# Performance work log

Measured on AMD Instinct MI355X. Metric: run time of the kernel, lower is better.

Reference implementation:

```python
"""Two-layer hybrid streaming-encoder trunk (chunk-causal, CHUNK = 64 frames).

Each layer (pre-norm, plain residual adds):
  h = RMSNorm(x); one combined input projection P = h @ W_in, columns partitioned into
    A: chunked banded softmax attention (own chunk + 8 previous chunks), clipped relative-position bias per head
    B: HGRN2 gated linear recurrence with state expansion and per-layer forget-gate lower bound (chunkwise form)
    C: multi-head latent attention (low-rank compressed q / kv, decoupled rotary key), block-causal over chunks
    G: three per-channel sigmoid gate logits (one D_MODEL-wide gate per branch)
  x += W_out( sum_n sigmoid(G_n) * (y_n @ W_br[n]) )
  x += W2 relu(W1 RMSNorm(x))^2
Final RMSNorm.
Inputs: x (BATCH, SEQ, D_MODEL) float32, positions (BATCH, SEQ) int32 absolute frame indices,
per-layer weights stacked on a leading DEPTH axis. Output: (BATCH, SEQ, D_MODEL).
"""
import jax, jax.numpy as jnp
from jax import lax

D_MODEL = 1024
BATCH = 4
SEQ = 8192
DEPTH = 2

CHUNK = 64
EPS = 1e-6

A_HEADS = 8
A_HEAD_DIM = 64
A_WIDTH = A_HEADS * A_HEAD_DIM
A_LEFT_CHUNKS = 8
A_MAX_REL = 128

B_HEADS = 8
B_KEY_DIM = 64
B_VAL_DIM = 64
B_KWIDTH = B_HEADS * B_KEY_DIM
B_VWIDTH = B_HEADS * B_VAL_DIM

C_HEADS = 8
C_Q_RANK = 256
C_KV_RANK = 128
C_NOPE = 64
C_ROPE = 32
C_V = 64
C_WIDTH = C_HEADS * C_V
C_QBLOCK = 128
ROPE_BASE = 10000.0

N_BRANCH = 3
BRANCH_WIDTH = 512
D_FF = 4 * D_MODEL

IN_SPLIT_SIZES = (A_WIDTH, A_WIDTH, A_WIDTH,
                  B_KWIDTH, B_KWIDTH, B_VWIDTH, B_VWIDTH,
                  C_Q_RANK, C_KV_RANK, C_ROPE,
                  N_BRANCH * D_MODEL)
IN_COLS = sum(IN_SPLIT_SIZES)


def rmsnorm(x, g):
    x32 = x.astype(jnp.float32)
    y = x32 * lax.rsqrt(jnp.mean(jnp.square(x32), axis=-1, keepdims=True) + EPS)
    return (y * g.astype(jnp.float32)).astype(x.dtype)


def rope(x, cos, sin):
    x1, x2 = jnp.split(x.astype(jnp.float32), 2, axis=-1)
    return jnp.concatenate([x1 * cos - x2 * sin, x2 * cos + x1 * sin], axis=-1).astype(x.dtype)


def chunked_relpos_attention(q, k, v, rel_table):
    bsz, seq, heads, dh = q.shape
    n_chunks = seq // CHUNK
    pad = A_LEFT_CHUNKS * CHUNK
    band = pad + CHUNK
    k_pad = jnp.pad(k, ((0, 0), (pad, 0), (0, 0), (0, 0)))
    v_pad = jnp.pad(v, ((0, 0), (pad, 0), (0, 0), (0, 0)))
    qi = jnp.arange(CHUNK)[:, None]
    kj = jnp.arange(band)[None, :]
    rel = jnp.clip(qi + pad - kj, -A_MAX_REL, A_MAX_REL) + A_MAX_REL
    bias = rel_table.astype(jnp.float32)[:, rel]
    q_chunks = q.reshape(bsz, n_chunks, CHUNK, heads, dh).transpose(1, 0, 2, 3, 4)
    scale = dh ** -0.5

    def one_chunk(args):
        c, q_blk = args
        k_band = lax.dynamic_slice_in_dim(k_pad, c * CHUNK, band, axis=1)
        v_band = lax.dynamic_slice_in_dim(v_pad, c * CHUNK, band, axis=1)
        s = jnp.einsum('bqhd,bkhd->bhqk', q_blk, k_band).astype(jnp.float32) * scale + bias
        valid = kj >= pad - c * CHUNK
        s = jnp.where(valid[None, None], s, -jnp.inf)
        p = jax.nn.softmax(s, axis=-1).astype(v.dtype)
        return jnp.einsum('bhqk,bkhd->bqhd', p, v_band)

    out = lax.map(one_chunk, (jnp.arange(n_chunks), q_chunks))
    return out.transpose(1, 0, 2, 3, 4).reshape(bsz, seq, heads * dh)


def hgrn2_recurrence(q, f_logit, i_val, g, lower_bound, norm_g):
    bsz, seq, _ = q.shape
    n_chunks = seq // CHUNK
    f32 = jnp.float32

    def to_chunks(t, d):
        return t.astype(f32).reshape(bsz, n_chunks, CHUNK, B_HEADS, d).transpose(1, 0, 3, 2, 4)

    z = to_chunks(f_logit, B_KEY_DIM)
    lb = lower_bound.reshape(1, B_HEADS, 1, B_KEY_DIM)
    log_f = jnp.logaddexp(jnp.log(lb), jnp.log1p(-lb) + jax.nn.log_sigmoid(z))
    k = (1.0 - lb) * jax.nn.sigmoid(-z)
    qc = jax.nn.silu(to_chunks(q, B_KEY_DIM))
    vc = to_chunks(i_val, B_VAL_DIM)
    causal = jnp.tril(jnp.ones((CHUNK, CHUNK), dtype=bool))[None, None, :, :, None]

    def step(state, blk):
        q_b, k_b, lf_b, v_b = blk
        cum = jnp.cumsum(lf_b, axis=2)
        diff = cum[:, :, :, None, :] - cum[:, :, None, :, :]
        decay = jnp.exp(jnp.where(causal, diff, -jnp.inf))
        scores = jnp.einsum('bhid,bhjd,bhijd->bhij', q_b, k_b, decay)
        o = (jnp.einsum('bhij,bhjv->bhiv', scores, v_b)
             + jnp.einsum('bhid,bhdv->bhiv', q_b * jnp.exp(cum), state))
        last = cum[:, :, -1:, :]
        state = (jnp.exp(last[:, :, 0, :])[..., None] * state
                 + jnp.einsum('bhjd,bhjv->bhdv', k_b * jnp.exp(last - cum), v_b))
        return state, o

    s0 = jnp.zeros((bsz, B_HEADS, B_KEY_DIM, B_VAL_DIM), f32)
    _, o = lax.scan(step, s0, (qc, k, log_f, vc))
    o = o.transpose(1, 0, 3, 2, 4).reshape(bsz, seq, B_HEADS, B_VAL_DIM)
    o = rmsnorm(o, norm_g) * jax.nn.silu(g.astype(f32).reshape(bsz, seq, B_HEADS, B_VAL_DIM))
    return o.reshape(bsz, seq, B_VWIDTH).astype(q.dtype)


def mla_attention(c_q, c_kv, k_rope_raw, positions, q_norm_g, kv_norm_g, w_uq, w_ukv):
    bsz, seq, _ = c_q.shape
    q = (rmsnorm(c_q, q_norm_g) @ w_uq).reshape(bsz, seq, C_HEADS, C_NOPE + C_ROPE)
    kv = (rmsnorm(c_kv, kv_norm_g) @ w_ukv).reshape(bsz, seq, C_HEADS, C_NOPE + C_V)
    q_nope, q_rope = q[..., :C_NOPE], q[..., C_NOPE:]
    k_nope, v = kv[..., :C_NOPE], kv[..., C_NOPE:]
    inv_freq = ROPE_BASE ** (-jnp.arange(0, C_ROPE, 2, dtype=jnp.float32) / C_ROPE)
    ang = positions.astype(jnp.float32)[..., None] * inv_freq
    cos, sin = jnp.cos(ang)[:, :, None, :], jnp.sin(ang)[:, :, None, :]
    q_rope = rope(q_rope, cos, sin)
    k_rope = rope(k_rope_raw[:, :, None, :], cos, sin)[:, :, 0, :]
    n_blocks = seq // C_QBLOCK

    def blocks(t):
        return t.reshape(bsz, n_blocks, C_QBLOCK, C_HEADS, t.shape[-1]).transpose(1, 0, 2, 3, 4)

    key_chunk = jnp.arange(seq) // CHUNK
    scale = (C_NOPE + C_ROPE) ** -0.5

    def one_block(args):
        blk, qn, qr = args
        s = (jnp.einsum('bqhd,bkhd->bhqk', qn, k_nope)
             + jnp.einsum('bqhr,bkr->bhqk', qr, k_rope)).astype(jnp.float32) * scale
        q_chunk = (blk * C_QBLOCK + jnp.arange(C_QBLOCK)) // CHUNK
        mask = key_chunk[None, :] <= q_chunk[:, None]
        s = jnp.where(mask[None, None], s, -jnp.inf)
        p = jax.nn.softmax(s, axis=-1).astype(v.dtype)
        return jnp.einsum('bhqk,bkhd->bqhd', p, v)

    out = lax.map(one_block, (jnp.arange(n_blocks), blocks(q_nope), blocks(q_rope)))
    return out.transpose(1, 0, 2, 3, 4).reshape(bsz, seq, C_WIDTH)


def setup_inputs(seed: int = 0) -> dict:
    key = jax.random.key(seed)
    ks = jax.random.split(key, 20)
    f32 = jnp.float32

    def nrm(k, shape, fan_in):
        return jax.random.normal(k, shape, f32) * (fan_in ** -0.5)

    def gain(k, shape):
        return 1.0 + 0.05 * jax.random.normal(k, shape, f32)

    x = jax.random.normal(ks[0], (BATCH, SEQ, D_MODEL), f32)
    offset = jax.random.randint(ks[1], (BATCH, 1), 0, 4096, dtype=jnp.int32)
    positions = offset + jnp.arange(SEQ, dtype=jnp.int32)[None, :]
    return {
        'x': x,
        'positions': positions,
        'norm_mix_g': gain(ks[2], (DEPTH, D_MODEL)),
        'w_in': nrm(ks[3], (DEPTH, D_MODEL, IN_COLS), D_MODEL),
        'rel_bias': 0.2 * jax.random.normal(ks[4], (DEPTH, A_HEADS, 2 * A_MAX_REL + 1), f32),
        'hgrn_lb_logits': jax.random.normal(ks[5], (DEPTH, B_KWIDTH), f32),
        'hgrn_norm_g': gain(ks[6], (DEPTH, B_VAL_DIM)),
        'mla_q_norm_g': gain(ks[7], (DEPTH, C_Q_RANK)),
        'mla_kv_norm_g': gain(ks[8], (DEPTH, C_KV_RANK)),
        'mla_w_uq': nrm(ks[9], (DEPTH, C_Q_RANK, C_HEADS * (C_NOPE + C_ROPE)), C_Q_RANK),
        'mla_w_ukv': nrm(ks[10], (DEPTH, C_KV_RANK, C_HEADS * (C_NOPE + C_V)), C_KV_RANK),
        'w_branch': nrm(ks[11], (DEPTH, N_BRANCH, BRANCH_WIDTH, D_MODEL), BRANCH_WIDTH),
        'w_out': nrm(ks[12], (DEPTH, D_MODEL, D_MODEL), D_MODEL),
        'norm_ffn_g': gain(ks[13], (DEPTH, D_MODEL)),
        'w_ff1': nrm(ks[14], (DEPTH, D_MODEL, D_FF), D_MODEL),
        'w_ff2': nrm(ks[15], (DEPTH, D_FF, D_MODEL), D_FF),
        'final_norm_g': gain(ks[16], (D_MODEL,)),
    }


def reference(x, positions, norm_mix_g, w_in, rel_bias, hgrn_lb_logits, hgrn_norm_g,
              mla_q_norm_g, mla_kv_norm_g, mla_w_uq, mla_w_ukv, w_branch, w_out,
              norm_ffn_g, w_ff1, w_ff2, final_norm_g):
    bsz, seq, _ = x.shape
    p_lb = jax.nn.softmax(hgrn_lb_logits.astype(jnp.float32), axis=0)
    lb_all = jnp.cumsum(p_lb, axis=0)
    lb_all = lb_all - lb_all[0:1]

    for l in range(DEPTH):
        h = rmsnorm(x, norm_mix_g[l])
        proj = h @ w_in[l]
        parts = []
        start = 0
        for size in IN_SPLIT_SIZES:
            parts.append(proj[..., start:start + size])
            start += size
        a_q, a_k, a_v, b_q, b_f, b_i, b_g, c_q, c_kv, c_kr, gate_logits = parts

        y_a = chunked_relpos_attention(
            a_q.reshape(bsz, seq, A_HEADS, A_HEAD_DIM),
            a_k.reshape(bsz, seq, A_HEADS, A_HEAD_DIM),
            a_v.reshape(bsz, seq, A_HEADS, A_HEAD_DIM),
            rel_bias[l])
        y_b = hgrn2_recurrence(b_q, b_f, b_i, b_g, lb_all[l], hgrn_norm_g[l])
        y_c = mla_attention(c_q, c_kv, c_kr, positions, mla_q_norm_g[l], mla_kv_norm_g[l],
                            mla_w_uq[l], mla_w_ukv[l])

        branches = jnp.stack([y_a.astype(h.dtype), y_b.astype(h.dtype), y_c.astype(h.dtype)], axis=2)
        up = jnp.einsum('bsnw,nwd->bsnd', branches, w_branch[l])
        gates = jax.nn.sigmoid(gate_logits.reshape(bsz, seq, N_BRANCH, D_MODEL))
        merged = jnp.sum(gates * up, axis=2)
        x = x + merged @ w_out[l]

        h2 = rmsnorm(x, norm_ffn_g[l])
        x = x + jnp.square(jax.nn.relu(h2 @ w_ff1[l])) @ w_ff2[l]

    return rmsnorm(x, final_norm_g)
```

## Files before the change

### kernel.hip

```cpp
#include <hip/hip_runtime.h>
#include <hip/hip_cooperative_groups.h>
#include <cstdio>
#include <cstdint>
namespace cg = cooperative_groups;

#define LAS __attribute__((address_space(3)))
typedef unsigned short bf16_t;
typedef short bf16x8 __attribute__((ext_vector_type(8)));
typedef float f32x4 __attribute__((ext_vector_type(4)));
typedef float f32x16 __attribute__((ext_vector_type(16)));
typedef unsigned u32x4 __attribute__((ext_vector_type(4)));
typedef unsigned u32x2 __attribute__((ext_vector_type(2)));
typedef float f32x2_t __attribute__((ext_vector_type(2)));
typedef __bf16 bf16x2_t __attribute__((ext_vector_type(2)));

__device__ __forceinline__ unsigned pk2(float lo, float hi) { f32x2_t v = {lo, hi}; bf16x2_t b = __builtin_convertvector(v, bf16x2_t); return __builtin_bit_cast(unsigned, b); }
__device__ __forceinline__ bf16_t f2bf(float f) { return (bf16_t)(pk2(f, 0.f) & 0xffffu); }
__device__ __forceinline__ float bflo(unsigned w) { return __uint_as_float(w << 16); }
__device__ __forceinline__ float bfhi(unsigned w) { return __uint_as_float(w & 0xffff0000u); }
__device__ __forceinline__ float ex2(float x) { return __builtin_amdgcn_exp2f(x); }
__device__ __forceinline__ float sigm(float x) { return __builtin_amdgcn_rcpf(1.0f + ex2(-1.4426950408889634f * x)); }
__device__ __forceinline__ int crow(int r, int hi) { return (r & 3) + 8 * (r >> 2) + 4 * hi; }
__device__ __forceinline__ float shx(float v, int mask, int lane) { return __int_as_float(__builtin_amdgcn_ds_bpermute((lane ^ mask) << 2, __float_as_int(v))); }
__device__ __forceinline__ float wave_sum(float v, int lane) {
// ... 179 lines not shown
#undef PG8_WAIT_L
#undef PG8_BAR
#undef PG8_SCHED
}
}

constexpr int DM = 1024, SEQ = 8192, MTOT = 32768, MH = 16384, NIN = 7168, FF = 4096;
constexpr float EPS = 1e-6f, LOG2E = 1.4426950408889634f;
constexpr int LDS_BYTES = 147456;
constexpr size_t MiB = 1u << 20;
constexpr size_t WS_CTL = 0;
constexpr size_t WS_W = 1 * MiB, W_LAYER = 36 * MiB;
constexpr size_t WO_IN = 0, WO_QK = 14 * MiB, WO_V = 15 * MiB, WO_BR = 16 * MiB, WO_OUT = 19 * MiB, WO_F1 = 21 * MiB, WO_F2 = 29 * MiB;
constexpr size_t W_LAYER_REAL = 37 * MiB;
constexpr size_t WS_DL = 75 * MiB;
constexpr size_t WS_XN = 80 * MiB;
constexpr size_t WS_CAT = 112 * MiB;
constexpr size_t WS_KR = 124 * MiB;
constexpr size_t WS_CS = 125 * MiB;
constexpr size_t WS_P = 144 * MiB;
constexpr size_t WS_G = 272 * MiB;
constexpr size_t WS_Q = 368 * MiB;
constexpr size_t WS_KN = 392 * MiB;
constexpr size_t WS_VT = 408 * MiB;
constexpr size_t WS_Y = 424 * MiB;
constexpr size_t WS_MG = 472 * MiB;
constexpr size_t WS_H = 144 * MiB;
static_assert(WS_W + 2 * W_LAYER_REAL <= WS_XN, "weights fit");

#define OPAQUE_TID(t) int t = threadIdx.x; asm volatile("" : "+v"(t))
__device__ __forceinline__ void norm_rows_bf16(const float* x, const float* g, bf16_t* dst, int rows, int NGW) {
    OPAQUE_TID(tid_); const int lane = tid_ & 63, gw = blockIdx.x * 8 + __builtin_amdgcn_readfirstlane(tid_ >> 6);
    for (int m = gw; m < rows; m += NGW) {
        const f32x4* xr = (const f32x4*)(x + (size_t)m * DM) + lane;
        f32x4 v[4]; float s = 0.f;
#pragma unroll
        for (int j = 0; j < 4; ++j) { v[j] = xr[64 * j]; s += (v[j].x * v[j].x + v[j].y * v[j].y) + (v[j].z * v[j].z + v[j].w * v[j].w); }
        const float r = 1.0f / sqrtf(wave_sum(s, lane) * (1.0f / DM) + EPS);
        unsigned long long* o8 = (unsigned long long*)(dst + (size_t)m * DM) + lane;
#pragma unroll
        for (int j = 0; j < 4; ++j) { const f32x4 gg = ((const f32x4*)g)[lane + 64 * j];
            o8[64 * j] = (unsigned long long)pk2(v[j].x * r * gg.x, v[j].y * r * gg.y) | ((unsigned long long)pk2(v[j].z * r * gg.z, v[j].w * r * gg.w) << 32); }
    }
}
__device__ __forceinline__ void norm_rows_f32_inplace(float* x, const float* g, int rows, int NGW) {
    OPAQUE_TID(tid_); const int lane = tid_ & 63, gw = blockIdx.x * 8 + __builtin_amdgcn_readfirstlane(tid_ >> 6);
    for (int m = gw; m < rows; m += NGW) {
        f32x4* xr = (f32x4*)(x + (size_t)m * DM) + lane;
        f32x4 v[4]; float s = 0.f;
#pragma unroll
        for (int j = 0; j < 4; ++j) { v[j] = xr[64 * j]; s += (v[j].x * v[j].x + v[j].y * v[j].y) + (v[j].z * v[j].z + v[j].w * v[j].w); }
        const float r = 1.0f / sqrtf(wave_sum(s, lane) * (1.0f / DM) + EPS);
#pragma unroll
        for (int j = 0; j < 4; ++j) { const f32x4 gg = ((const f32x4*)g)[lane + 64 * j]; xr[64 * j] = v[j] * r * gg; }
    }
}
__device__ __forceinline__ void mla_prep(const bf16_t* P, const int* pos, const float* gq, const float* gkv, bf16_t* cat, bf16_t* kr, float* cs, int NGW) {
    OPAQUE_TID(tid_); const int lane = tid_ & 63, gw = blockIdx.x * 8 + __builtin_amdgcn_readfirstlane(tid_ >> 6);
    for (int m = gw; m < MH; m += NGW) {
        const bf16_t* prow = P + (size_t)m * 4096 + 3584;
        { const u32x2 w = *(const u32x2*)(prow + 4 * lane);
          const float a = bflo(w.x), b = bfhi(w.x), c = bflo(w.y), d = bfhi(w.y);
          const float r = 1.0f / sqrtf(wave_sum((a * a + b * b) + (c * c + d * d), lane) * (1.0f / 256.0f) + EPS);
          const f32x4 gg = ((const f32x4*)gq)[lane];
          u32x2 o; o.x = pk2(a * r * gg.x, b * r * gg.y); o.y = pk2(c * r * gg.z, d * r * gg.w);
          *(u32x2*)(cat + (size_t)m * 384 + 4 * lane) = o; }
        { const unsigned w = *(const unsigned*)(prow + 256 + 2 * lane);
          const float a = bflo(w), b = bfhi(w);
          const float r = 1.0f / sqrtf(wave_sum(a * a + b * b, lane) * (1.0f / 128.0f) + EPS);
          *(unsigned*)(cat + (size_t)m * 384 + 256 + 2 * lane) = pk2(a * r * gkv[2 * lane], b * r * gkv[2 * lane + 1]); }
        if (lane < 16) {
            const float x1 = __uint_as_float((unsigned)prow[384 + lane] << 16), x2 = __uint_as_float((unsigned)prow[400 + lane] << 16);
            const float invf = exp2f(-(float)lane * 0.83048202372184059f);
            double fr = (double)pos[m] * (double)invf * 0.15915494309189535;
            fr -= rint(fr);
            const float c = __builtin_amdgcn_cosf((float)fr), s = __builtin_amdgcn_sinf((float)fr);
            cs[(size_t)m * 32 + lane] = c; cs[(size_t)m * 32 + 16 + lane] = s;
            kr[(size_t)m * 32 + lane] = f2bf(x1 * c - x2 * s); kr[(size_t)m * 32 + 16 + lane] = f2bf(x2 * c + x1 * s);
        }
    }
}

constexpr int VP = 72;
template <int ND0, int KP>
__device__ __forceinline__ void qk_tile(const LAS unsigned char* Ks, const bf16x8 (&qf)[ND0], f32x16& p0, f32x16& p1, int r32, int hi) {
#pragma unroll
    for (int r = 0; r < 16; ++r) { p0[r] = 0.f; p1[r] = 0.f; }
#pragma unroll
    for (int d0 = 0; d0 < ND0; ++d0) {
        const bf16x8 a0 = *(const LAS bf16x8*)(Ks + r32 * (KP * 2) + (16 * d0 + 8 * hi) * 2);
        const bf16x8 a1 = *(const LAS bf16x8*)(Ks + (r32 + 32) * (KP * 2) + (16 * d0 + 8 * hi) * 2);
        p0 = MFMA32(a0, qf[d0], p0); p1 = MFMA32(a1, qf[d0], p1);
    }
}
__device__ __forceinline__ void softmax_pv(f32x16& p0, f32x16& p1, f32x16 (&o)[2], float& m_run, float& l_run, const LAS unsigned char* Vts, LAS float* sc, int r32, int hi) {
    float mx = fmaxf(p0[0], p1[0]);
#pragma unroll
    for (int r = 1; r < 16; ++r) mx = fmaxf(mx, fmaxf(p0[r], p1[r]));
    mx = fmaxf(mx, shx(mx, 32, r32 + 32 * hi));
    const float mn = fmaxf(m_run, mx);
    const float alpha = ex2(m_run - mn);
    m_run = mn;
    float s = 0.f;
#pragma unroll
    for (int r = 0; r < 16; ++r) { p0[r] = ex2(p0[r] - mn); p1[r] = ex2(p1[r] - mn); s += p0[r] + p1[r]; }
    l_run = l_run * alpha + s;
    if (hi == 0) sc[r32] = alpha;
    LDS_WAIT();
#pragma unroll
    for (int g4 = 0; g4 < 4; ++g4) { const f32x4 a = *(const LAS f32x4*)(sc + 8 * g4 + 4 * hi);
#pragma unroll
        for (int e = 0; e < 4; ++e) { o[0][4 * g4 + e] *= a[e]; o[1][4 * g4 + e] *= a[e]; } }
    LDS_WAIT();
#pragma unroll
    for (int ks = 0; ks < 4; ++ks) {
        u32x4 pw;
        if (ks == 0) pw = (u32x4){pk2(p0[0], p0[1]), pk2(p0[2], p0[3]), pk2(p0[4], p0[5]), pk2(p0[6], p0[7])};
        else if (ks == 1) pw = (u32x4){pk2(p0[8], p0[9]), pk2(p0[10], p0[11]), pk2(p0[12], p0[13]), pk2(p0[14], p0[15])};
        else if (ks == 2) pw = (u32x4){pk2(p1[0], p1[1]), pk2(p1[2], p1[3]), pk2(p1[4], p1[5]), pk2(p1[6], p1[7])};
        else pw = (u32x4){pk2(p1[8], p1[9]), pk2(p1[10], p1[11]), pk2(p1[12], p1[13]), pk2(p1[14], p1[15])};
        const bf16x8 pa = __builtin_bit_cast(bf16x8, pw);
        const int kvb = 16 * (ks & 1) + 32 * (ks >> 1);
#pragma unroll
        for (int db = 0; db < 2; ++db) {
            const LAS unsigned char* vp = Vts + (32 * db + r32) * (VP * 2) + (kvb + 4 * hi) * 2;
            const u32x2 lo = *(const LAS u32x2*)vp, h2 = *(const LAS u32x2*)(vp + 16);
            const u32x4 vw = (u32x4){lo.x, lo.y, h2.x, h2.y};
            o[db] = MFMA32(pa, __builtin_bit_cast(bf16x8, vw), o[db]);
        }
    }
}
__device__ __forceinline__ void attn_finish(f32x16 (&o)[2], float l_run, bf16_t* y, size_t row0, int ldy, int col0, LAS float* sc, int r32, int hi) {
    const float lt = l_run + shx(l_run, 32, r32 + 32 * hi);
    if (hi == 0) sc[r32] = 1.0f / lt;
    LDS_WAIT();
#pragma unroll
    for (int g4 = 0; g4 < 4; ++g4) { const f32x4 a = *(const LAS f32x4*)(sc + 8 * g4 + 4 * hi);
#pragma unroll
        for (int e = 0; e < 4; ++e) { const int r = 4 * g4 + e; bf16_t* yp = y + (row0 + crow(r, hi)) * ldy + col0 + r32;
            yp[0] = f2bf(o[0][r] * a[e]); yp[32] = f2bf(o[1][r] * a[e]); } }
    LDS_WAIT();
}

__device__ __forceinline__ void mla_unit(const bf16_t* Q, const bf16_t* KN, const bf16_t* KR, const bf16_t* VT, const float* CS, bf16_t* Y, int bl, int h, int qb, LAS unsigned char* lds) {
    OPAQUE_TID(tid);
    constexpr int KP = 104, KBUF = 64 * KP * 2, VBUF = 64 * VP * 2, OFF_V = 2 * KBUF, OFF_SC = OFF_V + 2 * VBUF;
    const int lane = tid & 63, w = __builtin_amdgcn_readfirstlane(tid >> 6), r32 = lane & 31, hi = lane >> 5;
    const size_t rb = (size_t)bl * SEQ;
    LAS float* sc = (LAS float*)(lds + OFF_SC) + w * 32;
    const float QS = 0.10206207261596577f * LOG2E;
    bf16x8 qf[6];
    { const size_t qrow = rb + (size_t)qb * 256 + 32 * w + r32;
      const bf16_t* qp = Q + qrow * 768 + h * 96;
#pragma unroll
      for (int d0 = 0; d0 < 4; ++d0) { const u32x4 raw = *(const u32x4*)(qp + 16 * d0 + 8 * hi);
          u32x4 t; t.x = pk2(bflo(raw.x) * QS, bfhi(raw.x) * QS); t.y = pk2(bflo(raw.y) * QS, bfhi(raw.y) * QS); t.z = pk2(bflo(raw.z) * QS, bfhi(raw.z) * QS); t.w = pk2(bflo(raw.w) * QS, bfhi(raw.w) * QS);
          qf[d0] = __builtin_bit_cast(bf16x8, t); }
      const u32x4 r1 = *(const u32x4*)(qp + 64 + 8 * hi), r2 = *(const u32x4*)(qp + 80 + 8 * hi);
      const f32x4 c0 = *(const f32x4*)(CS + qrow * 32 + 8 * hi), c1 = *(const f32x4*)(CS + qrow * 32 + 8 * hi + 4);
      const f32x4 s0 = *(const f32x4*)(CS + qrow * 32 + 16 + 8 * hi), s1 = *(const f32x4*)(CS + qrow * 32 + 16 + 8 * hi + 4);
      const float x1[8] = {bflo(r1.x), bfhi(r1.x), bflo(r1.y), bfhi(r1.y), bflo(r1.z), bfhi(r1.z), bflo(r1.w), bfhi(r1.w)};
      const float x2[8] = {bflo(r2.x), bfhi(r2.x), bflo(r2.y), bfhi(r2.y), bflo(r2.z), bfhi(r2.z), bflo(r2.w), bfhi(r2.w)};
      const float cc[8] = {c0.x, c0.y, c0.z, c0.w, c1.x, c1.y, c1.z, c1.w}, ss[8] = {s0.x, s0.y, s0.z, s0.w, s1.x, s1.y, s1.z, s1.w};
      float o1[8], o2[8];
#pragma unroll
      for (int i = 0; i < 8; ++i) { o1[i] = (x1[i] * cc[i] - x2[i] * ss[i]) * QS; o2[i] = (x2[i] * cc[i] + x1[i] * ss[i]) * QS; }
      u32x4 t1 = (u32x4){pk2(o1[0], o1[1]), pk2(o1[2], o1[3]), pk2(o1[4], o1[5]), pk2(o1[6], o1[7])}, t2 = (u32x4){pk2(o2[0], o2[1]), pk2(o2[2], o2[3]), pk2(o2[4], o2[5]), pk2(o2[6], o2[7])};
      qf[4] = __builtin_bit_cast(bf16x8, t1); qf[5] = __builtin_bit_cast(bf16x8, t2); }
    const int T = 4 * qb + 4, tmax = 4 * qb + (w >> 1);
    const int krow = tid >> 3, kch = tid & 7;
    const int rrow = (tid & 255) >> 2, rch = tid & 3;
    const bf16_t* knp = KN + (rb + krow) * 512 + h * 64 + 8 * kch;
    const bf16_t* krp = KR + (rb + rrow) * 32 + 8 * rch;
    const bf16_t* vtp = VT + (size_t)(h * 64 + krow) * MH + rb + 8 * kch;
    u32x4 gk, gr = (u32x4){0u, 0u, 0u, 0u}, gv;
#define MLA_LOAD(t) do { gk = *(const u32x4*)(knp + (size_t)(t) * 64 * 512); if (tid < 256) gr = *(const u32x4*)(krp + (size_t)(t) * 64 * 32); gv = *(const u32x4*)(vtp + (size_t)(t) * 64); } while (0)
#define MLA_STORE(b) do { *(LAS u32x4*)(lds + (b) * KBUF + krow * (KP * 2) + kch * 16) = gk; if (tid < 256) *(LAS u32x4*)(lds + (b) * KBUF + rrow * (KP * 2) + 128 + rch * 16) = gr; \
        *(LAS u32x4*)(lds + OFF_V + (b) * VBUF + krow * (VP * 2) + kch * 16) = gv; } while (0)
    f32x16 o[2];
#pragma unroll
    for (int r = 0; r < 16; ++r) { o[0][r] = 0.f; o[1][r] = 0.f; }
    float m_run = -INFINITY, l_run = 0.f;
    MLA_LOAD(0); MLA_STORE(0);
    __syncthreads();
    for (int t = 0; t < T; ++t) {
        if (t + 1 < T) MLA_LOAD(t + 1);
        if (t <= tmax) {
            f32x16 p0, p1;
            qk_tile<6, KP>(lds + (t & 1) * KBUF, qf, p0, p1, r32, hi);
            softmax_pv(p0, p1, o, m_run, l_run, lds + OFF_V + (t & 1) * VBUF, sc, r32, hi);
        }
        if (t + 1 < T) MLA_STORE((t + 1) & 1);
        __syncthreads();
    }
#undef MLA_LOAD
#undef MLA_STORE
    attn_finish(o, l_run, Y, rb + (size_t)qb * 256 + 32 * w, 1536, 1024 + h * 64, sc, r32, hi);
    __syncthreads();
}

__device__ __forceinline__ void bandattn_unit(const bf16_t* P, const float* relb  , bf16_t* Y, int bl, int h, int grp, LAS unsigned char* lds) {
    OPAQUE_TID(tid);
    constexpr int KP = 72, KBUF = 64 * KP * 2, VBUF = 64 * VP * 2, OFF_V = 2 * KBUF, OFF_SC = OFF_V + 2 * VBUF, OFF_TB = OFF_SC + 8 * 128;
    const int lane = tid & 63, w = __builtin_amdgcn_readfirstlane(tid >> 6), r32 = lane & 31, hi = lane >> 5;
    const size_t rb = (size_t)bl * SEQ;
    LAS float* sc = (LAS float*)(lds + OFF_SC) + w * 32;
    LAS float* tb = (LAS float*)(lds + OFF_TB);
    if (tid < 257) tb[tid] = relb[tid] * LOG2E;
    const float QS = 0.125f * LOG2E;
    bf16x8 qf[4];
    { const size_t qrow = rb + (size_t)grp * 256 + 32 * w + r32;
      const bf16_t* qp = P + qrow * 4096 + h * 64;
#pragma unroll
      for (int d0 = 0; d0 < 4; ++d0) { const u32x4 raw = *(const u32x4*)(qp + 16 * d0 + 8 * hi);
          u32x4 t; t.x = pk2(bflo(raw.x) * QS, bfhi(raw.x) * QS); t.y = pk2(bflo(raw.y) * QS, bfhi(raw.y) * QS); t.z = pk2(bflo(raw.z) * QS, bfhi(raw.z) * QS); t.w = pk2(bflo(raw.w) * QS, bfhi(raw.w) * QS);
          qf[d0] = __builtin_bit_cast(bf16x8, t); } }
    const int c = 4 * grp + (w >> 1);
    const int kc0 = (4 * grp - 8) > 0 ? (4 * grp - 8) : 0, kc1 = 4 * grp + 3;
    const int krow = tid >> 3, kch = tid & 7;
    const int vkv = tid & 63, vch = tid >> 6;
    const bf16_t* kp = P + (rb + krow) * 4096 + 512 + h * 64 + 8 * kch;
    const bf16_t* vp = P + (rb + vkv) * 4096 + 1024 + h * 64 + 8 * vch;
    u32x4 gk, gv;
#define BA_LOAD(kc) do { gk = *(const u32x4*)(kp + (size_t)(kc) * 64 * 4096); gv = *(const u32x4*)(vp + (size_t)(kc) * 64 * 4096); } while (0)
#define BA_STORE(b) do { *(LAS u32x4*)(lds + (b) * KBUF + krow * (KP * 2) + kch * 16) = gk; \
        LAS bf16_t* vd = (LAS bf16_t*)(lds + OFF_V + (b) * VBUF) + (8 * vch) * VP + vkv; \
        vd[0 * VP] = (bf16_t)(gv.x & 0xffffu); vd[1 * VP] = (bf16_t)(gv.x >> 16); vd[2 * VP] = (bf16_t)(gv.y & 0xffffu); vd[3 * VP] = (bf16_t)(gv.y >> 16); \
        vd[4 * VP] = (bf16_t)(gv.z & 0xffffu); vd[5 * VP] = (bf16_t)(gv.z >> 16); vd[6 * VP] = (bf16_t)(gv.w & 0xffffu); vd[7 * VP] = (bf16_t)(gv.w >> 16); } while (0)
    f32x16 o[2];
#pragma unroll
    for (int r = 0; r < 16; ++r) { o[0][r] = 0.f; o[1][r] = 0.f; }
    float m_run = -INFINITY, l_run = 0.f;
    BA_LOAD(kc0); BA_STORE(0);
    __syncthreads();
    const int qpos = 64 * c + 32 * (w & 1) + r32;
    for (int kc = kc0, it = 0; kc <= kc1; ++kc, ++it) {
        if (kc + 1 <= kc1) BA_LOAD(kc + 1);
        if (kc >= c - 8 && kc <= c) {
            f32x16 p0, p1;
            qk_tile<4, KP>(lds + (it & 1) * KBUF, qf, p0, p1, r32, hi);
            if (c - kc >= 3) { const float bb = tb[256];
#pragma unroll
                for (int r = 0; r < 16; ++r) { p0[r] += bb; p1[r] += bb; }
            } else {
#pragma unroll
                for (int r = 0; r < 16; ++r) { const int d0 = qpos - (64 * kc + crow(r, hi));
                    int i0 = d0 < -128 ? -128 : (d0 > 128 ? 128 : d0), i1 = (d0 - 32) < -128 ? -128 : ((d0 - 32) > 128 ? 128 : (d0 - 32));
                    p0[r] += tb[i0 + 128]; p1[r] += tb[i1 + 128]; }
            }
            softmax_pv(p0, p1, o, m_run, l_run, lds + OFF_V + (it & 1) * VBUF, sc, r32, hi);
        }
        if (kc + 1 <= kc1) BA_STORE((it + 1) & 1);
        __syncthreads();
    }
#undef BA_LOAD
#undef BA_STORE
    attn_finish(o, l_run, Y, rb + (size_t)grp * 256 + 32 * w, 1536, h * 64, sc, r32, hi);
    __syncthreads();
}

__device__ __forceinline__ void hgrn_x_unit(bf16_t* P, const float* lbl, float* DLg, int layer, int bl, int h, int c, LAS unsigned char* lds) {
    OPAQUE_TID(tid);
    constexpr int RP = 144;
    constexpr int O_LF = 0, O_SEG = 16384, O_QT = 18432, O_KT = 27648, O_KH = 36864, O_VT = 46080;
    const int lane = tid & 63, w = __builtin_amdgcn_readfirstlane(tid >> 6), r32 = lane & 31, hi = lane >> 5;
    const int j = tid >> 3, c8 = tid & 7;
    const size_t rb = (size_t)bl * SEQ + (size_t)c * 64;
    LAS float* LF = (LAS float*)(lds + O_LF); LAS float* SEG = (LAS float*)(lds + O_SEG);
    bf16_t* base = P + (rb + j) * 4096 + h * 64 + 8 * c8;
    const u32x4 rq = *(const u32x4*)(base + 1536), rf = *(const u32x4*)(base + 2048), ri = *(const u32x4*)(base + 2560);
    float kk[8];
    { const float z[8] = {bflo(rf.x), bfhi(rf.x), bflo(rf.y), bfhi(rf.y), bflo(rf.z), bfhi(rf.z), bflo(rf.w), bfhi(rf.w)};
      float lf[8];
#pragma unroll
      for (int i = 0; i < 8; ++i) { const int d = h * 64 + 8 * c8 + i; const float lb = (layer == 0) ? 0.f : sigm(lbl[512 + d] - lbl[d]);
          const float sg = sigm(z[i]); const float f = lb + (1.0f - lb) * sg; lf[i] = fmaxf(__builtin_amdgcn_logf(f), -80.0f); kk[i] = (1.0f - lb) * (1.0f - sg); }
      *(LAS f32x4*)(LF + j * 64 + 8 * c8) = (f32x4){lf[0], lf[1], lf[2], lf[3]}; *(LAS f32x4*)(LF + j * 64 + 8 * c8 + 4) = (f32x4){lf[4], lf[5], lf[6], lf[7]}; }
    __syncthreads();
    { const int d = tid & 63, sg = tid >> 6; float v[8];
#pragma unroll
      for (int k = 0; k < 8; ++k) v[k] = LF[(8 * sg + k) * 64 + d];
#pragma unroll
      for (int k = 1; k < 8; ++k) v[k] += v[k - 1];
#pragma unroll
      for (int k = 0; k < 8; ++k) LF[(8 * sg + k) * 64 + d] = v[k];
      SEG[sg * 64 + d] = v[7]; }
    __syncthreads();
    { const int sg = j >> 3;
      float off[8], tot[8], mid[8];
#pragma unroll
      for (int i = 0; i < 8; ++i) { off[i] = 0.f; tot[i] = 0.f; mid[i] = 0.f; }
#pragma unroll
      for (int s2 = 0; s2 < 8; ++s2) { const f32x4 a = *(const LAS f32x4*)(SEG + s2 * 64 + 8 * c8), b = *(const LAS f32x4*)(SEG + s2 * 64 + 8 * c8 + 4);
          const float v8[8] = {a.x, a.y, a.z, a.w, b.x, b.y, b.z, b.w};
#pragma unroll
          for (int i = 0; i < 8; ++i) { if (s2 < sg) off[i] += v8[i]; tot[i] += v8[i]; if (s2 == 3) mid[i] = tot[i]; } }
      const f32x4 ca = *(const LAS f32x4*)(LF + j * 64 + 8 * c8), cb = *(const LAS f32x4*)(LF + j * 64 + 8 * c8 + 4);
      const float cl[8] = {ca.x, ca.y, ca.z, ca.w, cb.x, cb.y, cb.z, cb.w};
      const float qr[8] = {bflo(rq.x), bfhi(rq.x), bflo(rq.y), bfhi(rq.y), bflo(rq.z), bfhi(rq.z), bflo(rq.w), bfhi(rq.w)};
      float qt[8], kt[8], qh[8], kh[8];
#pragma unroll
      for (int i = 0; i < 8; ++i) { const float cum = cl[i] + off[i]; const float qs = qr[i] * sigm(qr[i]);
          qt[i] = qs * ex2(cum - mid[i]); kt[i] = kk[i] * ex2(mid[i] - cum); qh[i] = qs * ex2(cum); kh[i] = kk[i] * ex2(tot[i] - cum); }
      *(LAS u32x4*)(lds + O_QT + j * RP + c8 * 16) = (u32x4){pk2(qt[0], qt[1]), pk2(qt[2], qt[3]), pk2(qt[4], qt[5]), pk2(qt[6], qt[7])};
      *(LAS u32x4*)(lds + O_KT + j * RP + c8 * 16) = (u32x4){pk2(kt[0], kt[1]), pk2(kt[2], kt[3]), pk2(kt[4], kt[5]), pk2(kt[6], kt[7])};
      *(u32x4*)(base + 1536) = (u32x4){pk2(qh[0], qh[1]), pk2(qh[2], qh[3]), pk2(qh[4], qh[5]), pk2(qh[6], qh[7])};
      LAS bf16_t* khp = (LAS bf16_t*)(lds + O_KH) + (8 * c8) * 72 + j;
      LAS bf16_t* vtp = (LAS bf16_t*)(lds + O_VT) + (8 * c8) * 72 + j;
      const unsigned vw[4] = {ri.x, ri.y, ri.z, ri.w};
#pragma unroll
      for (int i = 0; i < 8; ++i) { khp[i * 72] = f2bf(kh[i]); vtp[i * 72] = (bf16_t)((i & 1) ? (vw[i >> 1] >> 16) : (vw[i >> 1] & 0xffffu)); }
      if (j == 0) { float* dlp = DLg + ((size_t)((bl * 8 + h) * 128 + c)) * 64 + 8 * c8;
          *(f32x4*)dlp = (f32x4){ex2(tot[0]), ex2(tot[1]), ex2(tot[2]), ex2(tot[3])}; *(f32x4*)(dlp + 4) = (f32x4){ex2(tot[4]), ex2(tot[5]), ex2(tot[6]), ex2(tot[7])}; } }
    __syncthreads();
    if (w < 4) {
        const int I = w >> 1, DV = w & 1;
        f32x16 o;
#pragma unroll
        for (int r = 0; r < 16; ++r) o[r] = 0.f;
        for (int J = 0; J <= I; ++J) {
            f32x16 p;
#pragma unroll
            for (int r = 0; r < 16; ++r) p[r] = 0.f;
#pragma unroll
            for (int ks = 0; ks < 4; ++ks) { const bf16x8 a = *(const LAS bf16x8*)(lds + O_KT + (32 * J + r32) * RP + (16 * ks + 8 * hi) * 2);
                const bf16x8 b = *(const LAS bf16x8*)(lds + O_QT + (32 * I + r32) * RP + (16 * ks + 8 * hi) * 2); p = MFMA32(a, b, p); }
            if (J == I) {
#pragma unroll
                for (int r = 0; r < 16; ++r) if (crow(r, hi) > r32) p[r] = 0.f;
            }
#pragma unroll
            for (int k2 = 0; k2 < 2; ++k2) {
                u32x4 pw;
                if (k2 == 0) pw = (u32x4){pk2(p[0], p[1]), pk2(p[2], p[3]), pk2(p[4], p[5]), pk2(p[6], p[7])};
                else pw = (u32x4){pk2(p[8], p[9]), pk2(p[10], p[11]), pk2(p[12], p[13]), pk2(p[14], p[15])};
                const LAS unsigned char* vp = lds + O_VT + (32 * DV + r32) * RP + (32 * J + 16 * k2 + 4 * hi) * 2;
                const u32x2 lo = *(const LAS u32x2*)vp, h2 = *(const LAS u32x2*)(vp + 16);
                const u32x4 vw4 = (u32x4){lo.x, lo.y, h2.x, h2.y};
                o = MFMA32(__builtin_bit_cast(bf16x8, pw), __builtin_bit_cast(bf16x8, vw4), o);
// ... 244 lines not shown
```

Before: 5.511 ms.

## Skew softmax/PV across wave groups, fold max into MFMA, lazy rescale

Both attention units now give half the waves a one-tile skew: they run softmax/PV on the previous K/V tile while the other half compute QK. This needs a third V buffer in LDS so the tile is still resident. The running max is subtracted by seeding the first QK MFMA accumulator with -m, and rescaling of the output and row sum only happens when the new max exceeds the old one by more than a threshold (lazy rescale). Other changes: the V layout in LDS is permuted so PV operands load as one 16-byte read, max is computed with 3-input fmax, and the cross-half reduction uses permlane32_swap. The costs are extra LDS, more register pressure, and looser numeric bounds from the lazy rescale threshold.

```diff
diff --git a/kernel.hip b/kernel.hip
--- a/kernel.hip
+++ b/kernel.hip
@@ -285,36 +285,43 @@
 }
 
 constexpr int VP = 72;
+__device__ __forceinline__ float max3f(float a, float b, float c) { return __builtin_fmaxf(__builtin_fmaxf(a, b), c); }
 template <int ND0, int KP>
-__device__ __forceinline__ void qk_tile(const LAS unsigned char* Ks, const bf16x8 (&qf)[ND0], f32x16& p0, f32x16& p1, int r32, int hi) {
-#pragma unroll
-    for (int r = 0; r < 16; ++r) { p0[r] = 0.f; p1[r] = 0.f; }
+__device__ __forceinline__ void qk_tile(const LAS unsigned char* Ks, const bf16x8 (&qf)[ND0], const f32x16& negm, f32x16& p0, f32x16& p1, int r32, int hi) {
 #pragma unroll
     for (int d0 = 0; d0 < ND0; ++d0) {
         const bf16x8 a0 = *(const LAS bf16x8*)(Ks + r32 * (KP * 2) + (16 * d0 + 8 * hi) * 2);
         const bf16x8 a1 = *(const LAS bf16x8*)(Ks + (r32 + 32) * (KP * 2) + (16 * d0 + 8 * hi) * 2);
-        p0 = MFMA32(a0, qf[d0], p0); p1 = MFMA32(a1, qf[d0], p1);
-    }
-}
-__device__ __forceinline__ void softmax_pv(f32x16& p0, f32x16& p1, f32x16 (&o)[2], float& m_run, float& l_run, const LAS unsigned char* Vts, LAS float* sc, int r32, int hi) {
-    float mx = fmaxf(p0[0], p1[0]);
-#pragma unroll
-    for (int r = 1; r < 16; ++r) mx = fmaxf(mx, fmaxf(p0[r], p1[r]));
-    mx = fmaxf(mx, shx(mx, 32, r32 + 32 * hi));
-    const float mn = fmaxf(m_run, mx);
-    const float alpha = ex2(m_run - mn);
-    m_run = mn;
+        if (d0 == 0) { p0 = MFMA32(a0, qf[0], negm); p1 = MFMA32(a1, qf[0], negm); }
+        else { p0 = MFMA32(a0, qf[d0], p0); p1 = MFMA32(a1, qf[d0], p1); }
+    }
+}
+__device__ __forceinline__ void softmax_pv(f32x16& p0, f32x16& p1, f32x16 (&o)[2], float& m_run, float& l_run, f32x16& negm, bool first, const LAS unsigned char* Vts, LAS float* sc, int r32, int hi) {
+    float a = max3f(p0[0], p0[1], p1[0]), b = max3f(p0[2], p0[3], p1[1]); a = max3f(a, p1[2], p1[3]);
+#pragma unroll
+    for (int r = 4; r < 16; r += 4) { a = max3f(a, p0[r], p0[r + 1]); b = max3f(b, p0[r + 2], p0[r + 3]); a = max3f(a, p1[r], p1[r + 1]); b = max3f(b, p1[r + 2], p1[r + 3]); }
+    float mx = __builtin_fmaxf(a, b);
+    { auto rr = __builtin_amdgcn_permlane32_swap(__float_as_uint(mx), __float_as_uint(mx), false, false); mx = __builtin_fmaxf(__uint_as_float(rr[0]), __uint_as_float(rr[1])); }
+    if (first || __any(mx > 8.0f)) {
+        const float dl = first ? mx : __builtin_fmaxf(mx, 0.f);
+        m_run += dl;
+#pragma unroll
+        for (int r = 0; r < 16; ++r) { p0[r] -= dl; p1[r] -= dl; negm[r] = -m_run; }
+        if (!first) {
+            const float al = ex2(-dl); l_run *= al;
+            if (hi == 0) sc[r32] = al;
+            LDS_WAIT();
+#pragma unroll
+            for (int g4 = 0; g4 < 4; ++g4) { const f32x4 av = *(const LAS f32x4*)(sc + 8 * g4 + 4 * hi);
+#pragma unroll
+                for (int e = 0; e < 4; ++e) { o[0][4 * g4 + e] *= av[e]; o[1][4 * g4 + e] *= av[e]; } }
+            LDS_WAIT();
+        }
+    }
     float s = 0.f;
 #pragma unroll
-    for (int r = 0; r < 16; ++r) { p0[r] = ex2(p0[r] - mn); p1[r] = ex2(p1[r] - mn); s += p0[r] + p1[r]; }
-    l_run = l_run * alpha + s;
-    if (hi == 0) sc[r32] = alpha;
-    LDS_WAIT();
-#pragma unroll
-    for (int g4 = 0; g4 < 4; ++g4) { const f32x4 a = *(const LAS f32x4*)(sc + 8 * g4 + 4 * hi);
-#pragma unroll
-        for (int e = 0; e < 4; ++e) { o[0][4 * g4 + e] *= a[e]; o[1][4 * g4 + e] *= a[e]; } }
-    LDS_WAIT();
+    for (int r = 0; r < 16; ++r) { p0[r] = ex2(p0[r]); p1[r] = ex2(p1[r]); s += p0[r] + p1[r]; }
+    l_run += s;
 #pragma unroll
     for (int ks = 0; ks < 4; ++ks) {
         u32x4 pw;
@@ -323,18 +330,16 @@
         else if (ks == 2) pw = (u32x4){pk2(p1[0], p1[1]), pk2(p1[2], p1[3]), pk2(p1[4], p1[5]), pk2(p1[6], p1[7])};
         else pw = (u32x4){pk2(p1[8], p1[9]), pk2(p1[10], p1[11]), pk2(p1[12], p1[13]), pk2(p1[14], p1[15])};
         const bf16x8 pa = __builtin_bit_cast(bf16x8, pw);
-        const int kvb = 16 * (ks & 1) + 32 * (ks >> 1);
 #pragma unroll
         for (int db = 0; db < 2; ++db) {
-            const LAS unsigned char* vp = Vts + (32 * db + r32) * (VP * 2) + (kvb + 4 * hi) * 2;
-            const u32x2 lo = *(const LAS u32x2*)vp, h2 = *(const LAS u32x2*)(vp + 16);
-            const u32x4 vw = (u32x4){lo.x, lo.y, h2.x, h2.y};
-            o[db] = MFMA32(pa, __builtin_bit_cast(bf16x8, vw), o[db]);
+            const bf16x8 vb = *(const LAS bf16x8*)(Vts + (32 * db + r32) * (VP * 2) + (16 * ks + 8 * hi) * 2);
+            o[db] = MFMA32(pa, vb, o[db]);
         }
     }
 }
 __device__ __forceinline__ void attn_finish(f32x16 (&o)[2], float l_run, bf16_t* y, size_t row0, int ldy, int col0, LAS float* sc, int r32, int hi) {
-    const float lt = l_run + shx(l_run, 32, r32 + 32 * hi);
+    float lt = l_run;
+    { auto rr = __builtin_amdgcn_permlane32_swap(__float_as_uint(lt), __float_as_uint(lt), false, false); lt = __uint_as_float(rr[0]) + __uint_as_float(rr[1]); }
     if (hi == 0) sc[r32] = 1.0f / lt;
     LDS_WAIT();
 #pragma unroll
@@ -347,7 +352,7 @@
 
 __device__ __forceinline__ void mla_unit(const bf16_t* Q, const bf16_t* KN, const bf16_t* KR, const bf16_t* VT, const float* CS, bf16_t* Y, int bl, int h, int qb, LAS unsigned char* lds) {
     OPAQUE_TID(tid);
-    constexpr int KP = 104, KBUF = 64 * KP * 2, VBUF = 64 * VP * 2, OFF_V = 2 * KBUF, OFF_SC = OFF_V + 2 * VBUF;
+    constexpr int KP = 104, KBUF = 64 * KP * 2, VBUF = 64 * VP * 2, OFF_V = 2 * KBUF, OFF_SC = OFF_V + 3 * VBUF;
     const int lane = tid & 63, w = __builtin_amdgcn_readfirstlane(tid >> 6), r32 = lane & 31, hi = lane >> 5;
     const size_t rb = (size_t)bl * SEQ;
     LAS float* sc = (LAS float*)(lds + OFF_SC) + w * 32;
@@ -370,32 +375,39 @@
       for (int i = 0; i < 8; ++i) { o1[i] = (x1[i] * cc[i] - x2[i] * ss[i]) * QS; o2[i] = (x2[i] * cc[i] + x1[i] * ss[i]) * QS; }
       u32x4 t1 = (u32x4){pk2(o1[0], o1[1]), pk2(o1[2], o1[3]), pk2(o1[4], o1[5]), pk2(o1[6], o1[7])}, t2 = (u32x4){pk2(o2[0], o2[1]), pk2(o2[2], o2[3]), pk2(o2[4], o2[5]), pk2(o2[6], o2[7])};
       qf[4] = __builtin_bit_cast(bf16x8, t1); qf[5] = __builtin_bit_cast(bf16x8, t2); }
-    const int T = 4 * qb + 4, tmax = 4 * qb + (w >> 1);
+    const int T = 4 * qb + 4;
+    const int qw = w;
+    const int tlast = 4 * qb + (qw >> 1);
+    const int grp = w >> 2;
     const int krow = tid >> 3, kch = tid & 7;
     const int rrow = (tid & 255) >> 2, rch = tid & 3;
     const bf16_t* knp = KN + (rb + krow) * 512 + h * 64 + 8 * kch;
     const bf16_t* krp = KR + (rb + rrow) * 32 + 8 * rch;
     const bf16_t* vtp = VT + (size_t)(h * 64 + krow) * MH + rb + 8 * kch;
+    const int vpos = 16 * (kch >> 1) + ((kch & 1) ? 4 : 0);
     u32x4 gk, gr = (u32x4){0u, 0u, 0u, 0u}, gv;
 #define MLA_LOAD(t) do { gk = *(const u32x4*)(knp + (size_t)(t) * 64 * 512); if (tid < 256) gr = *(const u32x4*)(krp + (size_t)(t) * 64 * 32); gv = *(const u32x4*)(vtp + (size_t)(t) * 64); } while (0)
-#define MLA_STORE(b) do { *(LAS u32x4*)(lds + (b) * KBUF + krow * (KP * 2) + kch * 16) = gk; if (tid < 256) *(LAS u32x4*)(lds + (b) * KBUF + rrow * (KP * 2) + 128 + rch * 16) = gr; \
-        *(LAS u32x4*)(lds + OFF_V + (b) * VBUF + krow * (VP * 2) + kch * 16) = gv; } while (0)
-    f32x16 o[2];
-#pragma unroll
-    for (int r = 0; r < 16; ++r) { o[0][r] = 0.f; o[1][r] = 0.f; }
-    float m_run = -INFINITY, l_run = 0.f;
-    MLA_LOAD(0); MLA_STORE(0);
-    __syncthreads();
+#define MLA_STORE(kb, vb) do { *(LAS u32x4*)(lds + (kb) * KBUF + krow * (KP * 2) + kch * 16) = gk; if (tid < 256) *(LAS u32x4*)(lds + (kb) * KBUF + rrow * (KP * 2) + 128 + rch * 16) = gr; \
+        LAS unsigned char* vd_ = lds + OFF_V + (vb) * VBUF + krow * (VP * 2) + vpos * 2; *(LAS u32x2*)vd_ = (u32x2){gv.x, gv.y}; *(LAS u32x2*)(vd_ + 16) = (u32x2){gv.z, gv.w}; } while (0)
+    f32x16 o[2], negm, p0, p1;
+#pragma unroll
+    for (int r = 0; r < 16; ++r) { o[0][r] = 0.f; o[1][r] = 0.f; negm[r] = 0.f; p0[r] = 0.f; p1[r] = 0.f; }
+    float m_run = 0.f, l_run = 0.f;
+    bool first = true;
+    MLA_LOAD(0); MLA_STORE(0, 0);
+    __syncthreads();
+    int vcur = 0, vprev = 2, vnext = 1;
+#pragma unroll 1
     for (int t = 0; t < T; ++t) {
         if (t + 1 < T) MLA_LOAD(t + 1);
-        if (t <= tmax) {
-            f32x16 p0, p1;
-            qk_tile<6, KP>(lds + (t & 1) * KBUF, qf, p0, p1, r32, hi);
-            softmax_pv(p0, p1, o, m_run, l_run, lds + OFF_V + (t & 1) * VBUF, sc, r32, hi);
-        }
-        if (t + 1 < T) MLA_STORE((t + 1) & 1);
+        if (grp == 1 && t >= 1 && t - 1 <= tlast) { softmax_pv(p0, p1, o, m_run, l_run, negm, first, lds + OFF_V + vprev * VBUF, sc, r32, hi); first = false; }
+        if (t <= tlast) qk_tile<6, KP>(lds + (t & 1) * KBUF, qf, negm, p0, p1, r32, hi);
+        if (grp == 0 && t <= tlast) { softmax_pv(p0, p1, o, m_run, l_run, negm, first, lds + OFF_V + vcur * VBUF, sc, r32, hi); first = false; }
+        if (t + 1 < T) MLA_STORE((t + 1) & 1, vnext);
         __syncthreads();
-    }
+        { const int tmp = vprev; vprev = vcur; vcur = vnext; vnext = tmp; }
+    }
+    if (grp == 1 && T - 1 <= tlast) softmax_pv(p0, p1, o, m_run, l_run, negm, first, lds + OFF_V + vprev * VBUF, sc, r32, hi);
 #undef MLA_LOAD
 #undef MLA_STORE
     attn_finish(o, l_run, Y, rb + (size_t)qb * 256 + 32 * w, 1536, 1024 + h * 64, sc, r32, hi);
@@ -404,7 +416,7 @@
 
 __device__ __forceinline__ void bandattn_unit(const bf16_t* P, const float* relb  , bf16_t* Y, int bl, int h, int grp, LAS unsigned char* lds) {
     OPAQUE_TID(tid);
-    constexpr int KP = 72, KBUF = 64 * KP * 2, VBUF = 64 * VP * 2, OFF_V = 2 * KBUF, OFF_SC = OFF_V + 2 * VBUF, OFF_TB = OFF_SC + 8 * 128;
+    constexpr int KP = 72, KBUF = 64 * KP * 2, VBUF = 64 * VP * 2, OFF_V = 2 * KBUF, OFF_SC = OFF_V + 3 * VBUF, OFF_TB = OFF_SC + 8 * 128;
     const int lane = tid & 63, w = __builtin_amdgcn_readfirstlane(tid >> 6), r32 = lane & 31, hi = lane >> 5;
     const size_t rb = (size_t)bl * SEQ;
     LAS float* sc = (LAS float*)(lds + OFF_SC) + w * 32;
@@ -419,45 +431,47 @@
           u32x4 t; t.x = pk2(bflo(raw.x) * QS, bfhi(raw.x) * QS); t.y = pk2(bflo(raw.y) * QS, bfhi(raw.y) * QS); t.z = pk2(bflo(raw.z) * QS, bfhi(raw.z) * QS); t.w = pk2(bflo(raw.w) * QS, bfhi(raw.w) * QS);
           qf[d0] = __builtin_bit_cast(bf16x8, t); } }
     const int c = 4 * grp + (w >> 1);
+    const int wg = w >> 2;
     const int kc0 = (4 * grp - 8) > 0 ? (4 * grp - 8) : 0, kc1 = 4 * grp + 3;
     const int krow = tid >> 3, kch = tid & 7;
     const int vkv = tid & 63, vch = tid >> 6;
+    const int vpos = (vkv & ~12) | ((vkv & 4) << 1) | ((vkv & 8) >> 1);
     const bf16_t* kp = P + (rb + krow) * 4096 + 512 + h * 64 + 8 * kch;
     const bf16_t* vp = P + (rb + vkv) * 4096 + 1024 + h * 64 + 8 * vch;
     u32x4 gk, gv;
 #define BA_LOAD(kc) do { gk = *(const u32x4*)(kp + (size_t)(kc) * 64 * 4096); gv = *(const u32x4*)(vp + (size_t)(kc) * 64 * 4096); } while (0)
-#define BA_STORE(b) do { *(LAS u32x4*)(lds + (b) * KBUF + krow * (KP * 2) + kch * 16) = gk; \
-        LAS bf16_t* vd = (LAS bf16_t*)(lds + OFF_V + (b) * VBUF) + (8 * vch) * VP + vkv; \
+#define BA_STORE(kb, vb) do { *(LAS u32x4*)(lds + (kb) * KBUF + krow * (KP * 2) + kch * 16) = gk; \
+        LAS bf16_t* vd = (LAS bf16_t*)(lds + OFF_V + (vb) * VBUF) + (8 * vch) * VP + vpos; \
         vd[0 * VP] = (bf16_t)(gv.x & 0xffffu); vd[1 * VP] = (bf16_t)(gv.x >> 16); vd[2 * VP] = (bf16_t)(gv.y & 0xffffu); vd[3 * VP] = (bf16_t)(gv.y >> 16); \
         vd[4 * VP] = (bf16_t)(gv.z & 0xffffu); vd[5 * VP] = (bf16_t)(gv.z >> 16); vd[6 * VP] = (bf16_t)(gv.w & 0xffffu); vd[7 * VP] = (bf16_t)(gv.w >> 16); } while (0)
-    f32x16 o[2];
-#pragma unroll
-    for (int r = 0; r < 16; ++r) { o[0][r] = 0.f; o[1][r] = 0.f; }
-    float m_run = -INFINITY, l_run = 0.f;
-    BA_LOAD(kc0); BA_STORE(0);
+    f32x16 o[2], negm, p0, p1;
+#pragma unroll
+    for (int r = 0; r < 16; ++r) { o[0][r] = 0.f; o[1][r] = 0.f; negm[r] = 0.f; p0[r] = 0.f; p1[r] = 0.f; }
+    float m_run = 0.f, l_run = 0.f;
+    bool first = true;
+    BA_LOAD(kc0); BA_STORE(0, 0);
     __syncthreads();
     const int qpos = 64 * c + 32 * (w & 1) + r32;
+#define BA_QK(kc, kb) do { qk_tile<4, KP>(lds + (kb) * KBUF, qf, negm, p0, p1, r32, hi); \
+        if (c - (kc) >= 3) { const float bb = tb[256]; _Pragma("unroll") for (int r = 0; r < 16; ++r) { p0[r] += bb; p1[r] += bb; } } \
+        else { _Pragma("unroll") for (int r = 0; r < 16; ++r) { const int d0 = qpos - (64 * (kc) + crow(r, hi)); \
+            const int i0 = d0 < -128 ? -128 : (d0 > 128 ? 128 : d0), i1 = (d0 - 32) < -128 ? -128 : ((d0 - 32) > 128 ? 128 : (d0 - 32)); \
+            p0[r] += tb[i0 + 128]; p1[r] += tb[i1 + 128]; } } } while (0)
+    int vcur = 0, vprev = 2, vnext = 1;
+#pragma unroll 1
     for (int kc = kc0, it = 0; kc <= kc1; ++kc, ++it) {
         if (kc + 1 <= kc1) BA_LOAD(kc + 1);
-        if (kc >= c - 8 && kc <= c) {
-            f32x16 p0, p1;
-            qk_tile<4, KP>(lds + (it & 1) * KBUF, qf, p0, p1, r32, hi);
-            if (c - kc >= 3) { const float bb = tb[256];
-#pragma unroll
-                for (int r = 0; r < 16; ++r) { p0[r] += bb; p1[r] += bb; }
-            } else {
-#pragma unroll
-                for (int r = 0; r < 16; ++r) { const int d0 = qpos - (64 * kc + crow(r, hi));
-                    int i0 = d0 < -128 ? -128 : (d0 > 128 ? 128 : d0), i1 = (d0 - 32) < -128 ? -128 : ((d0 - 32) > 128 ? 128 : (d0 - 32));
-                    p0[r] += tb[i0 + 128]; p1[r] += tb[i1 + 128]; }
-            }
-            softmax_pv(p0, p1, o, m_run, l_run, lds + OFF_V + (it & 1) * VBUF, sc, r32, hi);
-        }
-        if (kc + 1 <= kc1) BA_STORE((it + 1) & 1);
+        if (wg == 1 && it >= 1 && kc - 1 >= c - 8 && kc - 1 <= c) { softmax_pv(p0, p1, o, m_run, l_run, negm, first, lds + OFF_V + vprev * VBUF, sc, r32, hi); first = false; }
+        if (kc >= c - 8 && kc <= c) BA_QK(kc, it & 1);
+        if (wg == 0 && kc >= c - 8 && kc <= c) { softmax_pv(p0, p1, o, m_run, l_run, negm, first, lds + OFF_V + vcur * VBUF, sc, r32, hi); first = false; }
+        if (kc + 1 <= kc1) BA_STORE((it + 1) & 1, vnext);
         __syncthreads();
-    }
+        { const int tmp = vprev; vprev = vcur; vcur = vnext; vnext = tmp; }
+    }
+    if (wg == 1 && kc1 <= c) softmax_pv(p0, p1, o, m_run, l_run, negm, first, lds + OFF_V + vprev * VBUF, sc, r32, hi);
 #undef BA_LOAD
 #undef BA_STORE
+#undef BA_QK
     attn_finish(o, l_run, Y, rb + (size_t)grp * 256 + 32 * w, 1536, h * 64, sc, r32, hi);
     __syncthreads();
 }
```

Result: no change. 5.440 ms (-1.3%).
